# Optimization experiments

Hardware: AMD Instinct MI355X
Metric: run time of the kernel (lower is better)

## Reference

```python
import jax, jax.numpy as jnp
from jax import lax

D_MODEL = 1024
BATCH = 16
SEQ = 4096
DEPTH = 4

MIX_WIDTH = D_MODEL // 4
HEAD_DIM = 64
N_BRANCH = 4

A_WIDTH = MIX_WIDTH
A_GROUPS = A_WIDTH // HEAD_DIM
A_GROUP_DIM = A_WIDTH // A_GROUPS
A_CHUNK = 128

B_HEADS = MIX_WIDTH // HEAD_DIM
B_HEAD_DIM = HEAD_DIM
B_ROT_DIM = B_HEAD_DIM // 4
MOBA_BLOCK = 256
MOBA_TOPK = 3
MOBA_QBLK = 32

C_WIDTH = MIX_WIDTH
CONV_WIDTH = 3

D_HEADS = MIX_WIDTH // HEAD_DIM
D_NOPE = 64
D_ROPE = 32
D_V = 64
D_Q_LORA = 192
D_KV_LORA = 128
MLA_QBLK = 128

D_FF = 4 * D_MODEL
ROPE_THETA = 500000.0
NORM_EPS = 1e-6

SPLIT_SIZES = (A_WIDTH, A_WIDTH,
               B_HEADS * B_HEAD_DIM, B_HEADS * B_HEAD_DIM, B_HEADS * B_HEAD_DIM,
               C_WIDTH, C_WIDTH, C_WIDTH,
               D_Q_LORA, D_KV_LORA, D_ROPE,
               N_BRANCH * D_MODEL)
IN_COLS = (2 * A_WIDTH + 3 * B_HEADS * B_HEAD_DIM + 3 * C_WIDTH
           + D_Q_LORA + D_KV_LORA + D_ROPE + N_BRANCH * D_MODEL)


F32 = jnp.float32


def rms_norm(x, g):
    xf = x.astype(F32)
    y = xf * lax.rsqrt(jnp.mean(xf * xf, axis=-1, keepdims=True) + NORM_EPS)
    return (y * g.astype(F32)).astype(x.dtype)


def layer_norm(x, g, b):
    xf = x.astype(F32)
    mu = jnp.mean(xf, axis=-1, keepdims=True)
    xc = xf - mu
    var = jnp.mean(xc * xc, axis=-1, keepdims=True)
    return (xc * lax.rsqrt(var + 1e-5) * g.astype(F32) + b.astype(F32)).astype(x.dtype)


def rope_tables(dim, seq):
    inv = 1.0 / (ROPE_THETA ** (jnp.arange(0, dim, 2, dtype=F32) / dim))
    ang = jnp.arange(seq, dtype=F32)[:, None] * inv[None, :]
    return jnp.cos(ang), jnp.sin(ang)


def apply_rope(x, cos, sin):
    half = x.shape[-1] // 2
    x1 = x[..., :half].astype(F32)
    x2 = x[..., half:].astype(F32)
    c = cos[:, None, :]
    s = sin[:, None, :]
    return jnp.concatenate([x1 * c - x2 * s, x2 * c + x1 * s], axis=-1).astype(x.dtype)


def partial_rope(x, cos, sin):
    return jnp.concatenate([apply_rope(x[..., :B_ROT_DIM], cos, sin), x[..., B_ROT_DIM:]], axis=-1)


def split_columns(proj):
    parts = []
    start = 0
    for n in SPLIT_SIZES:
        parts.append(proj[..., start:start + n])
        start += n
    return parts


def chunked_sgu(u, v, ln_g, ln_b, w_s, b_s):
    bsz, s_len, _ = v.shape
    v = layer_norm(v, ln_g, ln_b)
    vc = v.reshape(bsz, s_len // A_CHUNK, A_CHUNK, A_GROUPS, A_GROUP_DIM)
    causal = jnp.arange(A_CHUNK)[:, None] >= jnp.arange(A_CHUNK)[None, :]
    w = jnp.where(causal[None], w_s, jnp.zeros((), w_s.dtype))
    sv = jnp.einsum('gts,bcsgd->bctgd', w, vc) + b_s.T[None, None, :, :, None]
    return u * sv.reshape(bsz, s_len, A_WIDTH)


def moba_attention(q, k, v):
    bsz, s_len, n_h, dh = q.shape
    s_pad = -(-s_len // MOBA_BLOCK) * MOBA_BLOCK
    pad = ((0, 0), (0, s_pad - s_len), (0, 0), (0, 0))
    qh = q.transpose(0, 2, 1, 3)
    kh = jnp.pad(k, pad).transpose(0, 2, 1, 3)
    vh = jnp.pad(v, pad).transpose(0, 2, 1, 3)
    nb = s_pad // MOBA_BLOCK
    n_cand = max(nb, MOBA_TOPK)
    kblk = kh.reshape(bsz, n_h, nb, MOBA_BLOCK, dh)
    vblk = vh.reshape(bsz, n_h, nb, MOBA_BLOCK, dh)
    kmean = jnp.mean(kblk.astype(F32), axis=3)
    scale = dh ** -0.5
    gather = jax.vmap(jax.vmap(lambda blocks, idx: blocks[idx]))
    kl = MOBA_TOPK * MOBA_BLOCK

    def step(i):
        q0 = i * MOBA_QBLK
        qb = lax.dynamic_slice_in_dim(qh, q0, MOBA_QBLK, axis=2)
        cur = q0 // MOBA_BLOCK
        gate = jnp.einsum('bhqd,bhnd->bhqn', qb.astype(F32), kmean)
        if n_cand > nb:
            gate = jnp.pad(gate, ((0, 0), (0, 0), (0, 0), (0, n_cand - nb)))
        gate = jnp.where(jnp.arange(n_cand) < cur, gate, -jnp.inf)
        _, idx = lax.top_k(gate, MOBA_TOPK)
        idx = jnp.minimum(idx, nb - 1)
        valid = jnp.arange(MOBA_TOPK) < cur
        ksel = gather(kblk, idx)
        vsel = gather(vblk, idx)
        s_sel = jnp.einsum('bhqd,bhqkld->bhqkl', qb, ksel, preferred_element_type=F32) * scale
        s_sel = jnp.where(valid[:, None], s_sel, -jnp.inf).reshape(bsz, n_h, MOBA_QBLK, kl)
        kown = lax.dynamic_slice_in_dim(kh, cur * MOBA_BLOCK, MOBA_BLOCK, axis=2)
        vown = lax.dynamic_slice_in_dim(vh, cur * MOBA_BLOCK, MOBA_BLOCK, axis=2)
        s_own = jnp.einsum('bhqd,bhld->bhql', qb, kown, preferred_element_type=F32) * scale
        qpos = q0 + jnp.arange(MOBA_QBLK)
        kpos = cur * MOBA_BLOCK + jnp.arange(MOBA_BLOCK)
        s_own = jnp.where(kpos[None, :] <= qpos[:, None], s_own, -jnp.inf)
        p = jax.nn.softmax(jnp.concatenate([s_sel, s_own], axis=-1), axis=-1)
        p_sel = p[..., :kl].reshape(bsz, n_h, MOBA_QBLK, MOBA_TOPK, MOBA_BLOCK).astype(v.dtype)
        p_own = p[..., kl:].astype(v.dtype)
        return (jnp.einsum('bhqkl,bhqkld->bhqd', p_sel, vsel)
                + jnp.einsum('bhql,bhld->bhqd', p_own, vown))

    outs = lax.map(step, jnp.arange(s_len // MOBA_QBLK))
    return outs.transpose(1, 0, 3, 2, 4).reshape(bsz, s_len, n_h * dh)


def short_conv_mixer(bg, cg, xin, w_conv):
    z = cg * xin
    z = lax.conv_general_dilated(z, w_conv[:, None, :], window_strides=(1,),
                                 padding=[(CONV_WIDTH - 1, 0)],
                                 dimension_numbers=('NWC', 'WIO', 'NWC'),
                                 feature_group_count=C_WIDTH)
    return bg * z


def mla_attention(cq, ckv, kr, q_norm_g, w_uq, kv_norm_g, w_ukv, cos, sin):
    bsz, s_len, _ = cq.shape
    q = jnp.einsum('bsr,rhe->bshe', rms_norm(cq, q_norm_g), w_uq)
    q_nope = q[..., :D_NOPE]
    q_rope = apply_rope(q[..., D_NOPE:], cos, sin)
    kv = jnp.einsum('bsr,rhe->bshe', rms_norm(ckv, kv_norm_g), w_ukv)
    k_nope = kv[..., :D_NOPE]
    v = kv[..., D_NOPE:]
    k_rope = apply_rope(kr[:, :, None, :], cos, sin)[:, :, 0, :]
    scale = (D_NOPE + D_ROPE) ** -0.5
    kpos = jnp.arange(s_len)

    def step(i):
        q0 = i * MLA_QBLK
        qn = lax.dynamic_slice_in_dim(q_nope, q0, MLA_QBLK, axis=1)
        qr = lax.dynamic_slice_in_dim(q_rope, q0, MLA_QBLK, axis=1)
        s = (jnp.einsum('bqhn,bkhn->bhqk', qn, k_nope, preferred_element_type=F32)
             + jnp.einsum('bqhr,bkr->bhqk', qr, k_rope, preferred_element_type=F32)) * scale
        qpos = q0 + jnp.arange(MLA_QBLK)
        s = jnp.where(kpos[None, :] <= qpos[:, None], s, -jnp.inf)
        p = jax.nn.softmax(s, axis=-1).astype(v.dtype)
        return jnp.einsum('bhqk,bkhd->bqhd', p, v)

    outs = lax.map(step, jnp.arange(s_len // MLA_QBLK))
    return outs.transpose(1, 0, 2, 3, 4).reshape(bsz, s_len, D_HEADS * D_V)


def hybrid_layer(x, g_pre_mix, w_in, a_ln_g, a_ln_b, a_w_s, a_b_s, c_w_conv,
                 d_q_norm_g, d_w_uq, d_kv_norm_g, d_w_ukv, w_branch, w_out, g_post_mix,
                 g_pre_mlp, w_mlp_in, w_mlp_out, g_post_mlp, cos_b, sin_b, cos_d, sin_d):
    bsz, s_len, _ = x.shape
    h = rms_norm(x, g_pre_mix)
    (a_u, a_v, b_q, b_k, b_v, c_b, c_c, c_x,
     d_cq, d_ckv, d_kr, gate_logits) = split_columns(h @ w_in)

    out_a = chunked_sgu(jax.nn.gelu(a_u), jax.nn.gelu(a_v), a_ln_g, a_ln_b, a_w_s, a_b_s)
    hs = (bsz, s_len, B_HEADS, B_HEAD_DIM)
    out_b = moba_attention(partial_rope(b_q.reshape(hs), cos_b, sin_b),
                           partial_rope(b_k.reshape(hs), cos_b, sin_b),
                           b_v.reshape(hs))
    out_c = short_conv_mixer(c_b, c_c, c_x, c_w_conv)
    out_d = mla_attention(d_cq, d_ckv, d_kr, d_q_norm_g, d_w_uq, d_kv_norm_g, d_w_ukv, cos_d, sin_d)

    gates = jax.nn.sigmoid(gate_logits.reshape(bsz, s_len, N_BRANCH, D_MODEL))
    branches = (out_a, out_b, out_c, out_d)
    merged = gates[:, :, 0, :] * (branches[0] @ w_branch[0])
    for i in range(1, N_BRANCH):
        merged = merged + gates[:, :, i, :] * (branches[i] @ w_branch[i])
    x = x + rms_norm(merged @ w_out, g_post_mix)

    h = rms_norm(x, g_pre_mlp)
    y = jnp.square(jax.nn.relu(h @ w_mlp_in)) @ w_mlp_out
    return x + rms_norm(y, g_post_mlp)


def setup_inputs(seed: int = 0) -> dict:
    key = jax.random.key(seed)
    ks = jax.random.split(key, 20)
    L = DEPTH

    def nrm(k, shape, fan_in):
        return jax.random.normal(k, shape, F32) * (fan_in ** -0.5)

    def gain(k, shape):
        return 1.0 + 0.05 * jax.random.normal(k, shape, F32)

    return {
        'x': jax.random.normal(ks[0], (BATCH, SEQ, D_MODEL), F32),
        'g_pre_mix': gain(ks[1], (L, D_MODEL)),
        'w_in': nrm(ks[2], (L, D_MODEL, IN_COLS), D_MODEL),
        'a_ln_g': gain(ks[3], (L, A_WIDTH)),
        'a_ln_b': 0.02 * jax.random.normal(ks[4], (L, A_WIDTH), F32),
        'a_w_s': nrm(ks[5], (L, A_GROUPS, A_CHUNK, A_CHUNK), A_CHUNK),
        'a_b_s': gain(ks[6], (L, A_GROUPS, A_CHUNK)),
        'c_w_conv': nrm(ks[7], (L, CONV_WIDTH, C_WIDTH), CONV_WIDTH),
        'd_q_norm_g': gain(ks[8], (L, D_Q_LORA)),
        'd_w_uq': nrm(ks[9], (L, D_Q_LORA, D_HEADS, D_NOPE + D_ROPE), D_Q_LORA),
        'd_kv_norm_g': gain(ks[10], (L, D_KV_LORA)),
        'd_w_ukv': nrm(ks[11], (L, D_KV_LORA, D_HEADS, D_NOPE + D_V), D_KV_LORA),
        'w_branch': nrm(ks[12], (L, N_BRANCH, MIX_WIDTH, D_MODEL), MIX_WIDTH),
        'w_out': nrm(ks[13], (L, D_MODEL, D_MODEL), D_MODEL),
        'g_post_mix': gain(ks[14], (L, D_MODEL)),
        'g_pre_mlp': gain(ks[15], (L, D_MODEL)),
        'w_mlp_in': nrm(ks[16], (L, D_MODEL, D_FF), D_MODEL),
        'w_mlp_out': nrm(ks[17], (L, D_FF, D_MODEL), D_FF),
        'g_post_mlp': gain(ks[18], (L, D_MODEL)),
    }


def reference(x, g_pre_mix, w_in, a_ln_g, a_ln_b, a_w_s, a_b_s, c_w_conv,
              d_q_norm_g, d_w_uq, d_kv_norm_g, d_w_ukv, w_branch, w_out, g_post_mix,
              g_pre_mlp, w_mlp_in, w_mlp_out, g_post_mlp):
    s_len = x.shape[1]
    cos_b, sin_b = rope_tables(B_ROT_DIM, s_len)
    cos_d, sin_d = rope_tables(D_ROPE, s_len)
    for l in range(DEPTH):
        x = hybrid_layer(x, g_pre_mix[l], w_in[l], a_ln_g[l], a_ln_b[l], a_w_s[l], a_b_s[l],
                         c_w_conv[l], d_q_norm_g[l], d_w_uq[l], d_kv_norm_g[l], d_w_ukv[l],
                         w_branch[l], w_out[l], g_post_mix[l], g_pre_mlp[l], w_mlp_in[l],
                         w_mlp_out[l], g_post_mlp[l], cos_b, sin_b, cos_d, sin_d)
    return x
```

## Files before the change

kernel.hip:

```cpp
#include <hip/hip_runtime.h>
#include <hip/hip_cooperative_groups.h>
#include <cstdio>
#include <cstdint>
#include <cmath>
namespace cg = cooperative_groups;

#define LAS __attribute__((address_space(3)))
typedef unsigned short bf16_t;
typedef short bf16x8 __attribute__((ext_vector_type(8)));
typedef short s16x4 __attribute__((ext_vector_type(4)));
typedef float f32x4 __attribute__((ext_vector_type(4)));
typedef float f32x2 __attribute__((ext_vector_type(2)));
typedef float f32x16 __attribute__((ext_vector_type(16)));
typedef unsigned u32x4 __attribute__((ext_vector_type(4)));
typedef unsigned u32x2 __attribute__((ext_vector_type(2)));
typedef __bf16 bf16x2_t __attribute__((ext_vector_type(2)));
#define DI __device__ __forceinline__

constexpr int T = 65536, DM = 1024, SEQ = 4096, NPANEL = 256, NL = 4, INC = 6496, DFF = 4096;
constexpr float EPS = 1e-6f;
constexpr float LOG2E = 1.4426950408889634f;
constexpr float C2M = 0.125f * LOG2E;
constexpr float C2D = 0.10206207261596575f * LOG2E;

// ... 8 lines not shown
constexpr size_t WS_KPART = WS_RSKV + 262144;
constexpr size_t WS_XB = WS_KPART + 524288;
constexpr size_t WS_P = WS_XB + (size_t)T * DM * 2;
constexpr size_t BUFB = 256ull * 256 * 2, PSTRIDE = 10 * BUFB;
constexpr size_t WS_U = WS_P + NPANEL * PSTRIDE;
constexpr size_t USTRIDE = PSTRIDE;
constexpr size_t WS_END = WS_U + NPANEL * USTRIDE;
constexpr size_t U_QD = 0, U_KD = 196608, U_VD = 327680;
constexpr size_t U_G = 0, U_M = 524288, U_MERGED = 786432;
enum { B_AU = 0, B_BQ = 1, B_CB = 2, B_CQ = 3, B_AV = 4, B_BK = 5, B_BV = 6, B_CC = 7, B_CX = 8, B_CKV = 9 };

constexpr int RING_BYTES = 131072, LDS_BYTES = 147456;

DI int opaque_tid() { int t = threadIdx.x; asm volatile("" : "+v"(t)); return t; }
DI unsigned cvtpk(float lo, float hi) { f32x2 v = {lo, hi}; bf16x2_t b = __builtin_convertvector(v, bf16x2_t); return __builtin_bit_cast(unsigned, b); }
DI float bf2f(short s) { return __uint_as_float(((unsigned)(unsigned short)s) << 16); }
DI float wave_sum(float v) {
#pragma unroll
    for (int o = 1; o < 64; o <<= 1) v += __shfl_xor(v, o);
    return v;
}
DI float gelu_tanh(float v) {
    const float z = 0.7978845608028654f * (v + 0.044715f * v * v * v);
    return v * __builtin_amdgcn_rcpf(1.f + __builtin_amdgcn_exp2f(-2.f * LOG2E * z));
}
DI float sigmoidf_(float v) { return __builtin_amdgcn_rcpf(1.f + __builtin_amdgcn_exp2f(-LOG2E * v)); }

namespace pg8 {
constexpr int BM = 256, BK = 64, HALF = 128, HTB = HALF * BK * 2;
DI int lds_byte(int r, int c) { const int st = (r >> 4) * 2 + (c >> 5), rr = r & 15, cc = c & 31, ob = rr * 64 + cc * 2; return st * 1024 + (ob ^ (((ob >> 9) & 1) << 5)); }
DI void stage_rc(int b, int& R, int& C) { const int st = b / 1024, sb = b % 1024, swz = sb ^ (((sb >> 9) & 1) << 5); R = (st >> 1) * 16 + swz / 64; C = (st & 1) * 32 + (swz % 64) / 2; }
DI int perm32(int rho) { const int n = rho >> 4, i = rho & 15; return 8 * (i >> 2) + 4 * n + (i & 3); }
struct Unit { int pm, pn; };
struct Gemm { const bf16_t* A; const bf16_t* Bt; int lda, ldb, K; };
struct Seq { int n, pm0, pms, pn0, pns;
    DI bool next(int i, Unit& u) const { if (i >= n) return false; u.pm = pm0 + i * pms; u.pn = pn0 + i * pns; return true; } };

template <class Epi>
DI void gemm_phase(LAS unsigned char* lds, const Gemm g, const Seq& S_in, const Epi& E) {
    Seq S = S_in; asm volatile("" : "+s"(S.n));
    const int tid = opaque_tid(), wid = __builtin_amdgcn_readfirstlane(tid >> 6), lane = tid & 63, wr = wid >> 2, wc = wid & 3, fr = lane & 15, fq = lane >> 4;
    int K = g.K; asm volatile("" : "+s"(K)); const int nt = K / BK;
    unsigned voffA[2], voffB[2];
#pragma unroll
    for (int i = 0; i < 2; ++i) { int R, C; stage_rc(tid * 16 + i * 8192, R, C); const int Rb = Epi::PERM ? ((R & ~31) + perm32(R & 31)) : R;
        voffA[i] = (unsigned)(R * g.lda + C) * 2u; voffB[i] = (unsigned)(Rb * g.ldb + C) * 2u; }
    const size_t kstep = (size_t)(BK * 2);
    const size_t hstepA = (size_t)HALF * g.lda * 2, hstepB = (size_t)HALF * g.ldb * 2;
    const size_t tstepA = 2 * hstepA, tstepB = 2 * hstepB;
    const unsigned ldsw = (unsigned)wid * 1024u;
    const int aoff = lds_byte(wr * 64 + fr, fq * 8), boff = lds_byte(wc * 32 + fr, fq * 8);
#define PG8_SA(b, h) (((b) * 2 + (h)) * HTB)
#define PG8_SB(b, h) ((4 + (b) * 2 + (h)) * HTB)
#define PG8_STAGE(bufoff, gbase, voff) do { _Pragma("unroll") for (int _i = 0; _i < 2; ++_i) \
        __builtin_amdgcn_global_load_lds((const unsigned*)((const char*)(gbase) + (voff)[_i]), (LAS unsigned*)(lds + (bufoff) + ldsw + _i * 8192), 16, 0, 0); } while (0)
#define PG8_LDA(dst, b, h) do { _Pragma("unroll") for (int m = 0; m < 4; ++m) _Pragma("unroll") for (int k = 0; k < 2; ++k) dst[m][k] = *(const LAS bf16x8*)(lds + PG8_SA(b, h) + aoff + m * 2048 + k * 1024); } while (0)
#define PG8_LDB(dst, b, h) do { _Pragma("unroll") for (int n = 0; n < 2; ++n) _Pragma("unroll") for (int k = 0; k < 2; ++k) dst[n][k] = *(const LAS bf16x8*)(lds + PG8_SB(b, h) + boff + n * 2048 + k * 1024); } while (0)
#define PG8_MMA(ai, bj, At, Bt) do { __builtin_amdgcn_s_setprio(1); _Pragma("unroll") for (int m = 0; m < 4; ++m) _Pragma("unroll") for (int n = 0; n < 2; ++n) _Pragma("unroll") for (int k = 0; k < 2; ++k) \
        acc[ai][bj][m][n] = __builtin_amdgcn_mfma_f32_16x16x32_bf16(Bt[n][k], At[m][k], acc[ai][bj][m][n], 0, 0, 0); __builtin_amdgcn_s_setprio(0); } while (0)
#define PG8_WAIT_V(n) asm volatile("s_waitcnt vmcnt(" #n ")" ::: "memory")
#define PG8_WAIT_L(n) asm volatile("s_waitcnt lgkmcnt(" #n ")" ::: "memory")
#define PG8_BAR __builtin_amdgcn_s_barrier()
#define PG8_SCHED __builtin_amdgcn_sched_barrier(0)
    Unit cur, nxt; int ui = 0;
    if (!S.next(0, cur)) return;
    f32x4 acc[2][2][4][2];
#pragma unroll
    for (int a = 0; a < 2; ++a)
#pragma unroll
        for (int b = 0; b < 2; ++b)
#pragma unroll
            for (int m = 0; m < 4; ++m)
#pragma unroll
                for (int n = 0; n < 2; ++n) acc[a][b][m][n] = (f32x4){0.f, 0.f, 0.f, 0.f};
    bf16x8 At[4][2], B0[2][2], B1[2][2];
    const char* cA = (const char*)g.A + (size_t)cur.pm * tstepA; const char* cB = (const char*)g.Bt + (size_t)cur.pn * tstepB;
    PG8_STAGE(PG8_SB(0, 0), cB, voffB); PG8_STAGE(PG8_SB(0, 1), cB + hstepB, voffB); PG8_STAGE(PG8_SA(0, 0), cA, voffA); PG8_STAGE(PG8_SA(0, 1), cA + hstepA, voffA);
    if (wr == 1) PG8_BAR;
    PG8_WAIT_V(2); PG8_BAR;
    PG8_STAGE(PG8_SB(1, 0), cB + kstep, voffB); PG8_STAGE(PG8_SA(1, 0), cA + kstep, voffA); PG8_STAGE(PG8_SB(1, 1), cB + hstepB + kstep, voffB);
    PG8_WAIT_V(6); PG8_BAR;
    for (;;) {
// ... 17 lines not shown
        if (wr == 0) PG8_BAR;
        E(acc, cur, wr, wc, fr, fq);
        if (!has_next) break;
#pragma unroll
        for (int a = 0; a < 2; ++a)
#pragma unroll
            for (int b = 0; b < 2; ++b)
#pragma unroll
                for (int m = 0; m < 4; ++m)
#pragma unroll
                    for (int n = 0; n < 2; ++n) acc[a][b][m][n] = (f32x4){0.f, 0.f, 0.f, 0.f};
        cur = nxt; cA = nA; cB = nB; ++ui;
        if (wr == 1) PG8_BAR;
    }
    PG8_WAIT_V(0);
    PG8_BAR;
#undef PG8_SA
#undef PG8_SB
#undef PG8_STAGE
#undef PG8_LDA
#undef PG8_LDB
#undef PG8_MMA
#undef PG8_WAIT_V
#undef PG8_WAIT_L
#undef PG8_BAR
#undef PG8_SCHED
}
}
using pg8::Unit;
typedef f32x4 Acc[2][2][4][2];

struct EpiInProj {
    static constexpr bool PERM = true;
    bf16_t* Pp; const float* rs; const float* cosb; const float* sinb; const float* cosd; const float* sind; float* kpart; int pos0;
    DI void operator()(const Acc& acc, const Unit& u, int wr, int wc, int fr, int fq) const {
        asm volatile("" : "+v"(fr), "+v"(fq));
        const int tile = u.pn; bf16_t* dst = Pp + (size_t)tile * 65536;
        const bool act = (tile == B_AU) || (tile == B_AV);
        const bool rope16 = ((tile == B_BQ) || (tile == B_BK)) && ((wc & 1) == 0);
        const float qs = (tile == B_BQ) ? C2M : 1.f;
        float csum[2][8];
#pragma unroll
        for (int bj = 0; bj < 2; ++bj)
#pragma unroll
            for (int e = 0; e < 8; ++e) csum[bj][e] = 0.f;
#pragma unroll
        for (int ai = 0; ai < 2; ++ai)
#pragma unroll
            for (int m = 0; m < 4; ++m) {
                const int row = ai * 128 + wr * 64 + m * 16 + fr; const float r = rs[row] * qs; const int pos = pos0 + row;
#pragma unroll
                for (int bj = 0; bj < 2; ++bj) {
                    const int c0 = bj * 128 + wc * 32 + fq * 8;
                    float v[8];
#pragma unroll
                    for (int e = 0; e < 8; ++e) v[e] = acc[ai][bj][m][e >> 2][e & 3] * r;
                    if (act) {
#pragma unroll
                        for (int e = 0; e < 8; ++e) v[e] = gelu_tanh(v[e]);
                    }
                    if (rope16) {
                        const f32x4 ca = *(const f32x4*)(cosb + pos * 8), cb2 = *(const f32x4*)(cosb + pos * 8 + 4);
                        const f32x4 sa = *(const f32x4*)(sinb + pos * 8), sb2 = *(const f32x4*)(sinb + pos * 8 + 4);
#pragma unroll
                        for (int e = 0; e < 8; ++e) { const float o = __shfl_xor(v[e], 16); const float c = e < 4 ? ca[e & 3] : cb2[e & 3], s = e < 4 ? sa[e & 3] : sb2[e & 3];
                            const float rot = (fq == 0) ? (v[e] * c - o * s) : (v[e] * c + o * s); if (fq < 2) v[e] = rot; }
                    }
                    if (tile == B_CKV && bj == 1 && wc == 0) {
                        const int ib = 8 * (fq & 1);
// ... 74 lines not shown
                    for (int e = 0; e < 8; ++e) v[e] = acc[ai][bj][m][e >> 2][e & 3] * r;
                    u32x4 w; w.x = cvtpk(v[0], v[1]); w.y = cvtpk(v[2], v[3]); w.z = cvtpk(v[4], v[5]); w.w = cvtpk(v[6], v[7]);
                    *(u32x4*)(dst + row * 256 + c0) = w;
                }
                asm volatile("" ::: "memory");
            }
    }
};
struct EpiG {
    static constexpr bool PERM = true;
    unsigned char* Gs; const float* rs;
    DI void operator()(const Acc& acc, const Unit& u, int wr, int wc, int fr, int fq) const {
        asm volatile("" : "+v"(fr), "+v"(fq));
        const int br = u.pn >> 2; u32x4* g = (u32x4*)(Gs + (size_t)br * 131072) + opaque_tid();
#pragma unroll
        for (int ai = 0; ai < 2; ++ai)
#pragma unroll
            for (int m = 0; m < 4; ++m) {
                const int row = ai * 128 + wr * 64 + m * 16 + fr; const float r = rs[row];
#pragma unroll
                for (int bj = 0; bj < 2; ++bj) {
                    float v[8];
#pragma unroll
                    for (int e = 0; e < 8; ++e) v[e] = sigmoidf_(acc[ai][bj][m][e >> 2][e & 3] * r);
                    u32x4 w; w.x = cvtpk(v[0], v[1]); w.y = cvtpk(v[2], v[3]); w.z = cvtpk(v[4], v[5]); w.w = cvtpk(v[6], v[7]);
                    g[((ai * 2 + bj) * 4 + m) * 512] = w;
                }
                asm volatile("" ::: "memory");
            }
    }
};
struct EpiY {
    static constexpr bool PERM = true;
    unsigned char* Gs; unsigned char* Ms; bf16_t* merged; int pnn;
    DI void operator()(const Acc& acc, const Unit& u, int wr, int wc, int fr, int fq) const {
        asm volatile("" : "+v"(fr), "+v"(fq));
        const int br = u.pm; const int tq = opaque_tid(); const u32x4* g = (const u32x4*)(Gs + (size_t)br * 131072) + tq; f32x4* ms = (f32x4*)Ms + tq;
#pragma unroll
        for (int ai = 0; ai < 2; ++ai)
#pragma unroll
            for (int m = 0; m < 4; ++m) {
                const int row = ai * 128 + wr * 64 + m * 16 + fr;
#pragma unroll
                for (int bj = 0; bj < 2; ++bj) {
                    const int k = (ai * 2 + bj) * 4 + m; const u32x4 gw = g[k * 512];
                    float gt[8]; gt[0] = __uint_as_float(gw.x << 16); gt[1] = __uint_as_float(gw.x & 0xffff0000u); gt[2] = __uint_as_float(gw.y << 16); gt[3] = __uint_as_float(gw.y & 0xffff0000u);
                    gt[4] = __uint_as_float(gw.z << 16); gt[5] = __uint_as_float(gw.z & 0xffff0000u); gt[6] = __uint_as_float(gw.w << 16); gt[7] = __uint_as_float(gw.w & 0xffff0000u);
                    f32x4 v0, v1;
#pragma unroll
                    for (int e = 0; e < 4; ++e) { v0[e] = acc[ai][bj][m][0][e] * gt[e]; v1[e] = acc[ai][bj][m][1][e] * gt[4 + e]; }
                    if (br > 0) { v0 += ms[(2 * k) * 512]; v1 += ms[(2 * k + 1) * 512]; }
                    if (br < 3) { ms[(2 * k) * 512] = v0; ms[(2 * k + 1) * 512] = v1; }
                    else { const int c0 = pnn * 256 + bj * 128 + wc * 32 + fq * 8;
                        u32x4 w; w.x = cvtpk(v0[0], v0[1]); w.y = cvtpk(v0[2], v0[3]); w.z = cvtpk(v1[0], v1[1]); w.w = cvtpk(v1[2], v1[3]);
                        *(u32x4*)(merged + row * 1024 + c0) = w; }
                }
                asm volatile("" ::: "memory");
            }
    }
};
struct EpiF32 {
    static constexpr bool PERM = false;
    float* Y; int accum;
    DI void operator()(const Acc& acc, const Unit& u, int wr, int wc, int fr, int fq) const {
        asm volatile("" : "+v"(fr), "+v"(fq));
#pragma unroll
        for (int ai = 0; ai < 2; ++ai)
#pragma unroll
            for (int m = 0; m < 4; ++m) {
                const int row = ai * 128 + wr * 64 + m * 16 + fr;
#pragma unroll
                for (int bj = 0; bj < 2; ++bj)
#pragma unroll
                    for (int n = 0; n < 2; ++n) { f32x4* p = (f32x4*)(Y + row * 1024 + u.pn * 256 + bj * 128 + wc * 32 + n * 16 + fq * 4);
                        f32x4 v = acc[ai][bj][m][n]; if (accum) v += *p; *p = v; }
                asm volatile("" ::: "memory");
            }
    }
};
struct EpiMlpIn {
    static constexpr bool PERM = true;
    bf16_t* Uo; const float* rs; int pn_base;
    DI void operator()(const Acc& acc, const Unit& u, int wr, int wc, int fr, int fq) const {
        asm volatile("" : "+v"(fr), "+v"(fq));
        const int ct = (u.pn - pn_base) * 256;
#pragma unroll
        for (int ai = 0; ai < 2; ++ai)
#pragma unroll
            for (int m = 0; m < 4; ++m) {
                const int row = ai * 128 + wr * 64 + m * 16 + fr; const float r = rs[row];
#pragma unroll
                for (int bj = 0; bj < 2; ++bj) {
                    const int c0 = ct + bj * 128 + wc * 32 + fq * 8; float v[8];
#pragma unroll
                    for (int e = 0; e < 8; ++e) { const float t = fmaxf(acc[ai][bj][m][e >> 2][e & 3] * r, 0.f); v[e] = t * t; }
                    u32x4 w; w.x = cvtpk(v[0], v[1]); w.y = cvtpk(v[2], v[3]); w.z = cvtpk(v[4], v[5]); w.w = cvtpk(v[6], v[7]);
                    *(u32x4*)(Uo + row * 2048 + c0) = w;
                }
                asm volatile("" ::: "memory");
            }
    }
};

DI int crow(int r, int hi) { return (r & 3) + 8 * (r >> 2) + 4 * hi; }
#define MFMA32(a, b, c) __builtin_amdgcn_mfma_f32_32x32x16_bf16((a), (b), (c), 0, 0, 0)
template <int DQK, bool MOBA>
DI void attn_unit(int b, int h, int qb, unsigned char* P, unsigned char* U, const float* kpart, LAS unsigned char* lds, int obuf) {
    constexpr int ND0 = DQK / 16, KSTR = DQK * 2 + 16, VSTR = 144;
    constexpr int L_K = 0, L_V = 13312, L_KM = 22528;
    constexpr float NEG = -1e30f;
    const int tid = opaque_tid(), lane = tid & 63, wid = __builtin_amdgcn_readfirstlane(tid >> 6), r = lane & 31, hh = lane >> 5;
    const int panel_q = b * 16 + qb;
    unsigned char* Pq = P + (size_t)panel_q * PSTRIDE; unsigned char* Uq = U + (size_t)panel_q * USTRIDE;
    const bf16_t* qrow = MOBA ? (const bf16_t*)(Pq + B_BQ * BUFB) + (32 * wid + r) * 256 + h * 64 : (const bf16_t*)(Uq + U_QD) + (32 * wid + r) * 384 + h * 96;
    bf16x8 qf[ND0];
#pragma unroll
    for (int d0 = 0; d0 < ND0; ++d0) qf[d0] = *(const bf16x8*)(qrow + 16 * d0 + 8 * hh);
// ... 223 lines not shown
    const double c = (qi == 0) ? cs : (qi == 1) ? -sn : (qi == 2) ? -cs : sn;
    s_out = (float)s; c_out = (float)c;
}

__global__ void __launch_bounds__(512, 2) hybrid_fwd(Params p) {
    extern __shared__ __attribute__((aligned(16))) unsigned char lds_raw[];
    LAS unsigned char* lds = (LAS unsigned char*)lds_raw;
    cg::grid_group grid = cg::this_grid();
    const int tid = threadIdx.x, lane = tid & 63, wid = __builtin_amdgcn_readfirstlane(tid >> 6);
    const int G = gridDim.x, bx = blockIdx.x;
    unsigned char* ws = p.ws;
    float* cosb = (float*)(ws + WS_TAB + TB_COSB); float* sinb = (float*)(ws + WS_TAB + TB_SINB);
    float* cosd = (float*)(ws + WS_TAB + TB_COSD); float* sind = (float*)(ws + WS_TAB + TB_SIND);
    float* rs0 = (float*)(ws + WS_RS0); float* rs1 = (float*)(ws + WS_RS1); float* rsq = (float*)(ws + WS_RSQ); float* rskv = (float*)(ws + WS_RSKV);
    float* kpart = (float*)(ws + WS_KPART);
    bf16_t* xb = (bf16_t*)(ws + WS_XB);
    unsigned char* Pb = ws + WS_P; unsigned char* Ub = ws + WS_U;

    {
        LAS float* scr = (LAS float*)(lds + wid * 16384);
        const int gw = bx * 8 + wid, NGW = G * 8;
        for (int l = 0; l < NL; ++l)
            for (int j = 0; j < 35; ++j) { const TJob t = get_job(p, l, j); const int nit = (t.kdst / 64) * (t.ndst / 32);
                for (int it = gw; it < nit; it += NGW) transpose_item(t, scr, it, lane); }
        const int gt = bx * 512 + tid, NGT = G * 512;
        for (int idx = gt; idx < NL * 65536; idx += NGT) { const int l = idx >> 16, e = idx & 65535, tt = (e >> 7) & 127, s = e & 127;
            const float v = (s <= tt) ? p.a_w_s[idx] : 0.f; ((bf16_t*)(ws + WS_W + (size_t)l * W_LAYER + OW_S))[e] = (bf16_t)(cvtpk(v, 0.f) & 0xffffu); }
        for (int idx = gt; idx < SEQ * 8; idx += NGT) { const int pos = idx >> 3, i = idx & 7; const float ang = (float)pos * p.invb[i]; float s, c; sincos_d(ang, s, c); cosb[idx] = c; sinb[idx] = s; }
        for (int idx = gt; idx < SEQ * 16; idx += NGT) { const int pos = idx >> 4, i = idx & 15; const float ang = (float)pos * p.invd[i]; float s, c; sincos_d(ang, s, c); cosd[idx] = c; sind[idx] = s; }
        for (int panel = bx; panel < NPANEL; panel += G) prep_panel(p.x + (size_t)panel * 256 * DM, xb + (size_t)panel * 256 * DM, rs0 + panel * 256, wid, lane);
    }
    grid.sync();

    for (int l = 0; l < NL; ++l) {
        unsigned char* wl = ws + WS_W + (size_t)l * W_LAYER;
        for (int panel = bx; panel < NPANEL; panel += G) {
            unsigned char* Pp = Pb + (size_t)panel * PSTRIDE; unsigned char* Up = Ub + (size_t)panel * USTRIDE;
            const int pos0 = (panel & 15) * 256;
            {
                pg8::Gemm g{xb, (const bf16_t*)(wl + OW_IN), 1024, 1024, 1024}; pg8::Seq S{10, panel, 0, 0, 1};
                EpiInProj E{(bf16_t*)Pp, rs0 + panel * 256, cosb, sinb, cosd, sind, kpart + (size_t)panel * 512, pos0};
                pg8::gemm_phase<EpiInProj>(lds, g, S, E);
            }
            {
                const int tq = opaque_tid(); const int row = tq >> 1, hf = tq & 1;
                const bf16_t* cq = (const bf16_t*)(Pp + B_CQ * BUFB) + row * 256 + hf * 96; float s = 0.f;
#pragma unroll
                for (int k = 0; k < 12; ++k) { const bf16x8 v = *(const bf16x8*)(cq + 8 * k);
#pragma unroll
                    for (int e = 0; e < 8; ++e) { const float f = bf2f(v[e]); s += f * f; } }
                s += __shfl_xor(s, 1);
                const bf16_t* ck = (const bf16_t*)(Pp + B_CKV * BUFB) + row * 256 + hf * 64; float s2 = 0.f;
#pragma unroll
                for (int k = 0; k < 8; ++k) { const bf16x8 v = *(const bf16x8*)(ck + 8 * k);
#pragma unroll
                    for (int e = 0; e < 8; ++e) { const float f = bf2f(v[e]); s2 += f * f; } }
                s2 += __shfl_xor(s2, 1);
                if (hf == 0) { rsq[panel * 256 + row] = 1.0f / sqrtf(s * (1.f / 192.f) + EPS); rskv[panel * 256 + row] = 1.0f / sqrtf(s2 * (1.f / 128.f) + EPS); }
                __syncthreads();
            }
            {
                pg8::Gemm g{(const bf16_t*)(Pp + B_CQ * BUFB), (const bf16_t*)(wl + OW_UQ), 256, 256, 256}; pg8::Seq S{2, 0, 0, 0, 1};
                EpiUpQ E{(bf16_t*)(Up + U_QD), rsq + panel * 256, cosd, sind, pos0};
                pg8::gemm_phase<EpiUpQ>(lds, g, S, E);
            }
            {
                pg8::Gemm g{(const bf16_t*)(Pp + B_CKV * BUFB), (const bf16_t*)(wl + OW_UKV), 256, 128, 128}; pg8::Seq S{2, 0, 0, 0, 1};
                EpiUpKV E{(bf16_t*)(Up + U_KD), (bf16_t*)(Up + U_VD), rskv + panel * 256};
                pg8::gemm_phase<EpiUpKV>(lds, g, S, E);
            }
            for (int c = 0; c < 2; ++c) {
                constexpr int VS = 272;
                {
                    const int tq = opaque_tid(); const int t = tq >> 2, part = tq & 3;
                    const bf16_t* vp = (const bf16_t*)(Pp + B_AV * BUFB) + (128 * c + t) * 256 + part * 64;
                    bf16x8 vv[8]; float s = 0.f, s2 = 0.f;
#pragma unroll
                    for (int k = 0; k < 8; ++k) { vv[k] = *(const bf16x8*)(vp + 8 * k);
#pragma unroll
                        for (int e = 0; e < 8; ++e) { const float f = bf2f(vv[k][e]); s += f; s2 += f * f; } }
                    s += __shfl_xor(s, 1); s += __shfl_xor(s, 2); s2 += __shfl_xor(s2, 1); s2 += __shfl_xor(s2, 2);
                    const float mean = s * (1.f / 256.f), var = fmaxf(s2 * (1.f / 256.f) - mean * mean, 0.f), rstd = 1.0f / sqrtf(var + 1e-5f);
                    const float* lg = p.a_ln_g + l * 256 + part * 64; const float* lb = p.a_ln_b + l * 256 + part * 64;
#pragma unroll
                    for (int k = 0; k < 8; ++k)
#pragma unroll
                        for (int e = 0; e < 8; ++e) { const int ch = part * 64 + 8 * k + e; const float f = (bf2f(vv[k][e]) - mean) * rstd * lg[8 * k + e] + lb[8 * k + e];
                            *(LAS unsigned short*)(lds + ch * VS + t * 2) = (unsigned short)(cvtpk(f, 0.f) & 0xffffu); }
                }
                __syncthreads();
                {
                    const int tq = opaque_tid(); const int lq = tq & 63; const int g4 = wid & 3, th = wid >> 2, r = lq & 31, hh = lq >> 5;
                    const bf16_t* Wg = (const bf16_t*)(wl + OW_S) + (size_t)g4 * 128 * 128;
                    const float* bs = p.a_b_s + (l * 4 + g4) * 128;
                    bf16_t* au = (bf16_t*)(Pp + B_AU * BUFB);
#pragma unroll
                    for (int tb = 0; tb < 2; ++tb) {
                        const int t0 = 64 * th + 32 * tb;
                        f32x16 a0, a1;
#pragma unroll
// ... 15 lines not shown
        }
        grid.sync();
        for (int panel = bx; panel < NPANEL; panel += G) {
            unsigned char* Pp = Pb + (size_t)panel * PSTRIDE; const int pos0 = (panel & 15) * 256;
            const float* wc = p.c_w_conv + l * 3 * 256;
            const int tqc = opaque_tid();
            for (int it = 0; it < 16; ++it) {
                const int item = it * 512 + tqc, row = item >> 5, ch = (item & 31) * 8; const int pos = pos0 + row;
                float z[3][8];
#pragma unroll
                for (int d = 0; d < 3; ++d) {
                    if (pos - d >= 0) { const int rr = row - d; const unsigned char* Pz = rr >= 0 ? Pp : Pp - PSTRIDE; const int ri = rr >= 0 ? rr : rr + 256;
                        const bf16x8 cc = *(const bf16x8*)((const bf16_t*)(Pz + B_CC * BUFB) + ri * 256 + ch), cx = *(const bf16x8*)((const bf16_t*)(Pz + B_CX * BUFB) + ri * 256 + ch);
#pragma unroll
                        for (int e = 0; e < 8; ++e) z[d][e] = bf2f(cc[e]) * bf2f(cx[e]); }
                    else {
#pragma unroll
                        for (int e = 0; e < 8; ++e) z[d][e] = 0.f; }
                }
                bf16_t* cbp = (bf16_t*)(Pp + B_CB * BUFB) + row * 256 + ch; const bf16x8 cb = *(const bf16x8*)cbp; float o[8];
#pragma unroll
                for (int e = 0; e < 8; ++e) o[e] = bf2f(cb[e]) * (wc[ch + e] * z[2][e] + wc[256 + ch + e] * z[1][e] + wc[512 + ch + e] * z[0][e]);
                u32x4 w; w.x = cvtpk(o[0], o[1]); w.y = cvtpk(o[2], o[3]); w.z = cvtpk(o[4], o[5]); w.w = cvtpk(o[6], o[7]);
                *(u32x4*)cbp = w;
            }
        }
        for (int v = bx; v < 256; v += G) {
            const int bh = v >> 2, s = v & 3, b = bh >> 2, h = bh & 3;
            for (int i = 0; i < 4; ++i) { const int qb = (i == 0) ? s : (i == 1) ? 7 - s : (i == 2) ? 8 + s : 15 - s;
                attn_unit<64, true>(b, h, qb, Pb, Ub, kpart, lds, B_BQ);
                attn_unit<96, false>(b, h, qb, Pb, Ub, kpart, lds, B_CQ); }
        }
        grid.sync();
        for (int panel = bx; panel < NPANEL; panel += G) {
            unsigned char* Pp = Pb + (size_t)panel * PSTRIDE; unsigned char* Up = Ub + (size_t)panel * USTRIDE;
            for (int pnn = 0; pnn < 4; ++pnn) {
                {
                    pg8::Gemm g{xb, (const bf16_t*)(wl + OW_G), 1024, 1024, 1024}; pg8::Seq S{4, panel, 0, pnn, 4};
                    EpiG E{Up + U_G, rs0 + panel * 256};
                    pg8::gemm_phase<EpiG>(lds, g, S, E);
                }
                {
                    pg8::Gemm g{(const bf16_t*)Pp, (const bf16_t*)(wl + OW_B), 256, 256, 256}; pg8::Seq S{4, 0, 1, pnn, 4};
                    EpiY E{Up + U_G, Up + U_M, (bf16_t*)(Up + U_MERGED), pnn};
                    pg8::gemm_phase<EpiY>(lds, g, S, E);
                }
            }
            {
                pg8::Gemm g{(const bf16_t*)(Up + U_MERGED), (const bf16_t*)(wl + OW_OUT), 1024, 1024, 1024}; pg8::Seq S{4, 0, 0, 0, 1};
                EpiF32 E{(float*)Pp, 0};
                pg8::gemm_phase<EpiF32>(lds, g, S, E);
            }
            float* xo = p.out + (size_t)panel * 256 * DM;
            norm_step((const float*)Pp, (l == 0) ? p.x + (size_t)panel * 256 * DM : xo, xo, xb + (size_t)panel * 256 * DM, rs1 + panel * 256, p.g_post_mix + l * DM, wid, lane);
            __syncthreads();
            for (int hf = 0; hf < 2; ++hf) {
                {
                    pg8::Gemm g{xb, (const bf16_t*)(wl + OW_1), 1024, 1024, 1024}; pg8::Seq S{8, panel, 0, hf * 8, 1};
                    EpiMlpIn E{(bf16_t*)Up, rs1 + panel * 256, hf * 8};
                    pg8::gemm_phase<EpiMlpIn>(lds, g, S, E);
                }
                {
                    pg8::Gemm g{(const bf16_t*)Up, (const bf16_t*)(wl + OW_2) + hf * 2048, 2048, 4096, 2048}; pg8::Seq S{4, 0, 0, 0, 1};
                    EpiF32 E{(float*)Pp, hf};
                    pg8::gemm_phase<EpiF32>(lds, g, S, E);
                }
            }
            norm_step((const float*)Pp, xo, xo, xb + (size_t)panel * 256 * DM, rs0 + panel * 256, p.g_post_mlp + l * DM, wid, lane);
            __syncthreads();
        }
    }
}

extern "C" void kernel_launch(void* const* d_in, const int* in_sizes, int n_in, void* d_out, int out_size, void* d_ws, size_t ws_size, hipStream_t stream) {
    static int grid = 0;
    if (grid == 0) {
        if (n_in != 19 || out_size != T * DM || ws_size < WS_END) { fprintf(stderr, "kernel_launch: unexpected shapes (n_in %d out %d ws %zu need %zu)\n", n_in, out_size, ws_size, (size_t)WS_END); grid = -1; return; }
        int dev = 0, cus = 0, per_cu = 0;
        hipGetDevice(&dev); hipDeviceGetAttribute(&cus, hipDeviceAttributeMultiprocessorCount, dev);
        hipFuncSetAttribute((const void*)hybrid_fwd, hipFuncAttributeMaxDynamicSharedMemorySize, LDS_BYTES);
        hipOccupancyMaxActiveBlocksPerMultiprocessor(&per_cu, (const void*)hybrid_fwd, 512, LDS_BYTES);
        if (per_cu < 1) per_cu = 1;
        (void)hipGetLastError();
        grid = cus * per_cu; if (grid > 256) grid = 256;
    }
    if (grid < 0) return;
    Params p{};
    const float** pp = (const float**)&p;
    for (int i = 0; i < 19; ++i) pp[i] = (const float*)d_in[i];
    p.out = (float*)d_out; p.ws = (unsigned char*)d_ws;
    for (int i = 0; i < 8; ++i) p.invb[i] = 1.0f / powf(500000.0f, (float)(2 * i) / 16.0f);
    for (int i = 0; i < 16; ++i) p.invd[i] = 1.0f / powf(500000.0f, (float)(2 * i) / 32.0f);
    void* args[] = {&p};
    hipError_t e = hipLaunchCooperativeKernel((const void*)hybrid_fwd, dim3(grid), dim3(512), args, LDS_BYTES, stream);
    if (e != hipSuccess) fprintf(stderr, "cooperative launch failed: %s (grid %d)\n", hipGetErrorString(e), grid);
}
```

Before: 17.09 ms.

## Distribute per-panel GEMMs across 8-block groups with interleaved tile work

Replaces the one-block-per-panel loop for the input projection, gate/branch, output projection and MLP GEMMs with groups of 8 blocks that split each group of 8 panels' tiles among their members. Each phase is separated by grid-wide syncs, and the Seq/Gemm descriptors gain panel-stride addressing so that epilogues find per-panel buffers. The aim is to have co-scheduled blocks share weight tiles in L2, since neighbouring blocks now work on the same weight columns, and to balance work better. The cost is many more grid.sync barriers per layer, plus a per-block scratch area for the gate buffers.

```diff
diff --git a/kernel.hip b/kernel.hip
--- a/kernel.hip
+++ b/kernel.hip
@@ -64,9 +64,10 @@
 DI void stage_rc(int b, int& R, int& C) { const int st = b / 1024, sb = b % 1024, swz = sb ^ (((sb >> 9) & 1) << 5); R = (st >> 1) * 16 + swz / 64; C = (st & 1) * 32 + (swz % 64) / 2; }
 DI int perm32(int rho) { const int n = rho >> 4, i = rho & 15; return 8 * (i >> 2) + 4 * n + (i & 3); }
 struct Unit { int pm, pn; };
-struct Gemm { const bf16_t* A; const bf16_t* Bt; int lda, ldb, K; };
-struct Seq { int n, pm0, pms, pn0, pns;
-    DI bool next(int i, Unit& u) const { if (i >= n) return false; u.pm = pm0 + i * pms; u.pn = pn0 + i * pns; return true; } };
+struct Gemm { const bf16_t* A; const bf16_t* Bt; int lda, ldb, K; size_t astride; };
+struct Seq { int n, q0, qs, nper, pm0, pmpl, pmr, pn0, pnpl, pnr;
+    DI bool next(int i, Unit& u) const { if (i >= n) return false; const int q = q0 + i * qs, pl = q / nper, r = q - pl * nper;
+        u.pm = pm0 + pl * pmpl + r * pmr; u.pn = pn0 + pl * pnpl + r * pnr; return true; } };
 
 template <class Epi>
 DI void gemm_phase(LAS unsigned char* lds, const Gemm g, const Seq& S_in, const Epi& E) {
@@ -79,7 +80,7 @@
         voffA[i] = (unsigned)(R * g.lda + C) * 2u; voffB[i] = (unsigned)(Rb * g.ldb + C) * 2u; }
     const size_t kstep = (size_t)(BK * 2);
     const size_t hstepA = (size_t)HALF * g.lda * 2, hstepB = (size_t)HALF * g.ldb * 2;
-    const size_t tstepA = 2 * hstepA, tstepB = 2 * hstepB;
+    const size_t tstepA = g.astride, tstepB = 2 * hstepB;
     const unsigned ldsw = (unsigned)wid * 1024u;
     const int aoff = lds_byte(wr * 64 + fr, fq * 8), boff = lds_byte(wc * 32 + fr, fq * 8);
 #define PG8_SA(b, h) (((b) * 2 + (h)) * HTB)
@@ -163,9 +164,10 @@
 
 struct EpiInProj {
     static constexpr bool PERM = true;
-    bf16_t* Pp; const float* rs; const float* cosb; const float* sinb; const float* cosd; const float* sind; float* kpart; int pos0;
+    unsigned char* Pb_; const float* rs0_; const float* cosb; const float* sinb; const float* cosd; const float* sind; float* kpart_;
     DI void operator()(const Acc& acc, const Unit& u, int wr, int wc, int fr, int fq) const {
         asm volatile("" : "+v"(fr), "+v"(fq));
+        const int panel = u.pm; bf16_t* Pp = (bf16_t*)(Pb_ + (size_t)panel * PSTRIDE); const float* rs = rs0_ + panel * 256; float* kpart = kpart_ + (size_t)panel * 512; const int pos0 = (panel & 15) * 256;
         const int tile = u.pn; bf16_t* dst = Pp + (size_t)tile * 65536;
         const bool act = (tile == B_AU) || (tile == B_AV);
         const bool rope16 = ((tile == B_BQ) || (tile == B_BK)) && ((wc & 1) == 0);
@@ -306,10 +308,10 @@
 };
 struct EpiY {
     static constexpr bool PERM = true;
-    unsigned char* Gs; unsigned char* Ms; bf16_t* merged; int pnn;
+    unsigned char* Gs; unsigned char* Ms; bf16_t* merged; int pnn; int brbase;
     DI void operator()(const Acc& acc, const Unit& u, int wr, int wc, int fr, int fq) const {
         asm volatile("" : "+v"(fr), "+v"(fq));
-        const int br = u.pm; const int tq = opaque_tid(); const u32x4* g = (const u32x4*)(Gs + (size_t)br * 131072) + tq; f32x4* ms = (f32x4*)Ms + tq;
+        const int br = u.pm - brbase; const int tq = opaque_tid(); const u32x4* g = (const u32x4*)(Gs + (size_t)br * 131072) + tq; f32x4* ms = (f32x4*)Ms + tq;
 #pragma unroll
         for (int ai = 0; ai < 2; ++ai)
 #pragma unroll
@@ -335,9 +337,10 @@
 };
 struct EpiF32 {
     static constexpr bool PERM = false;
-    float* Y; int accum;
+    float* Yb; int accum;
     DI void operator()(const Acc& acc, const Unit& u, int wr, int wc, int fr, int fq) const {
         asm volatile("" : "+v"(fr), "+v"(fq));
+        float* Y = Yb + (size_t)u.pm * (PSTRIDE / 4);
 #pragma unroll
         for (int ai = 0; ai < 2; ++ai)
 #pragma unroll
@@ -354,9 +357,10 @@
 };
 struct EpiMlpIn {
     static constexpr bool PERM = true;
-    bf16_t* Uo; const float* rs; int pn_base;
+    unsigned char* Ub_; const float* rs1_; int pn_base;
     DI void operator()(const Acc& acc, const Unit& u, int wr, int wc, int fr, int fq) const {
         asm volatile("" : "+v"(fr), "+v"(fq));
+        bf16_t* Uo = (bf16_t*)(Ub_ + (size_t)u.pm * USTRIDE); const float* rs = rs1_ + u.pm * 256;
         const int ct = (u.pn - pn_base) * 256;
 #pragma unroll
         for (int ai = 0; ai < 2; ++ai)
@@ -646,16 +650,21 @@
     }
     grid.sync();
 
+    const int NG = G >> 3, gid0 = (G == 256) ? ((bx & 7) * 4 + (bx >> 6)) : (bx >> 3), mem = (G == 256) ? ((bx >> 3) & 7) : (bx & 7);
+    const bool ingrp = (bx < NG * 8);
+    unsigned char* Uw = Ub + (size_t)bx * USTRIDE;
     for (int l = 0; l < NL; ++l) {
         unsigned char* wl = ws + WS_W + (size_t)l * W_LAYER;
-        for (int panel = bx; panel < NPANEL; panel += G) {
+        if (ingrp) for (int gq = gid0; gq < 32; gq += NG) {
+            pg8::Gemm g{xb, (const bf16_t*)(wl + OW_IN), 1024, 1024, 1024, (size_t)256 * 1024 * 2}; pg8::Seq S{10, mem, 8, 10, gq * 8, 1, 0, 0, 0, 1};
+            EpiInProj E{Pb, rs0, cosb, sinb, cosd, sind, kpart};
+            pg8::gemm_phase<EpiInProj>(lds, g, S, E);
+        }
+        grid.sync();
+        if (ingrp) for (int gq = gid0; gq < 32; gq += NG) {
+            const int panel = gq * 8 + mem;
             unsigned char* Pp = Pb + (size_t)panel * PSTRIDE; unsigned char* Up = Ub + (size_t)panel * USTRIDE;
             const int pos0 = (panel & 15) * 256;
-            {
-                pg8::Gemm g{xb, (const bf16_t*)(wl + OW_IN), 1024, 1024, 1024}; pg8::Seq S{10, panel, 0, 0, 1};
-                EpiInProj E{(bf16_t*)Pp, rs0 + panel * 256, cosb, sinb, cosd, sind, kpart + (size_t)panel * 512, pos0};
-                pg8::gemm_phase<EpiInProj>(lds, g, S, E);
-            }
             {
                 const int tq = opaque_tid(); const int row = tq >> 1, hf = tq & 1;
                 const bf16_t* cq = (const bf16_t*)(Pp + B_CQ * BUFB) + row * 256 + hf * 96; float s = 0.f;
@@ -674,12 +683,12 @@
                 __syncthreads();
             }
             {
-                pg8::Gemm g{(const bf16_t*)(Pp + B_CQ * BUFB), (const bf16_t*)(wl + OW_UQ), 256, 256, 256}; pg8::Seq S{2, 0, 0, 0, 1};
+                pg8::Gemm g{(const bf16_t*)(Pp + B_CQ * BUFB), (const bf16_t*)(wl + OW_UQ), 256, 256, 256, 0}; pg8::Seq S{2, 0, 1, 2, 0, 0, 0, 0, 0, 1};
                 EpiUpQ E{(bf16_t*)(Up + U_QD), rsq + panel * 256, cosd, sind, pos0};
                 pg8::gemm_phase<EpiUpQ>(lds, g, S, E);
             }
             {
-                pg8::Gemm g{(const bf16_t*)(Pp + B_CKV * BUFB), (const bf16_t*)(wl + OW_UKV), 256, 128, 128}; pg8::Seq S{2, 0, 0, 0, 1};
+                pg8::Gemm g{(const bf16_t*)(Pp + B_CKV * BUFB), (const bf16_t*)(wl + OW_UKV), 256, 128, 128, 0}; pg8::Seq S{2, 0, 1, 2, 0, 0, 0, 0, 0, 1};
                 EpiUpKV E{(bf16_t*)(Up + U_KD), (bf16_t*)(Up + U_VD), rskv + panel * 256};
                 pg8::gemm_phase<EpiUpKV>(lds, g, S, E);
             }
@@ -761,43 +770,51 @@
                 attn_unit<96, false>(b, h, qb, Pb, Ub, kpart, lds, B_CQ); }
         }
         grid.sync();
+        if (ingrp) for (int gq = gid0; gq < 32; gq += NG)
+            for (int q = mem; q < 32; q += 8) {
+                const int panel = gq * 8 + (q >> 2), pnn = q & 3;
+                {
+                    pg8::Gemm g{xb, (const bf16_t*)(wl + OW_G), 1024, 1024, 1024, (size_t)256 * 1024 * 2}; pg8::Seq S{4, 0, 1, 4, panel, 0, 0, pnn, 0, 4};
+                    EpiG E{Uw + U_G, rs0 + panel * 256};
+                    pg8::gemm_phase<EpiG>(lds, g, S, E);
+                }
+                {
+                    pg8::Gemm g{(const bf16_t*)Pb, (const bf16_t*)(wl + OW_B), 256, 256, 256, BUFB}; pg8::Seq S{4, 0, 1, 4, panel * 10, 0, 1, pnn, 0, 4};
+                    EpiY E{Uw + U_G, Uw + U_M, (bf16_t*)(Ub + (size_t)panel * USTRIDE + U_MERGED), pnn, panel * 10};
+                    pg8::gemm_phase<EpiY>(lds, g, S, E);
+                }
+            }
+        grid.sync();
+        if (ingrp) for (int gq = gid0; gq < 32; gq += NG) {
+            pg8::Gemm g{(const bf16_t*)(Ub + U_MERGED), (const bf16_t*)(wl + OW_OUT), 1024, 1024, 1024, USTRIDE}; pg8::Seq S{4, mem, 8, 4, gq * 8, 1, 0, 0, 0, 1};
+            EpiF32 E{(float*)Pb, 0};
+            pg8::gemm_phase<EpiF32>(lds, g, S, E);
+        }
+        grid.sync();
         for (int panel = bx; panel < NPANEL; panel += G) {
-            unsigned char* Pp = Pb + (size_t)panel * PSTRIDE; unsigned char* Up = Ub + (size_t)panel * USTRIDE;
-            for (int pnn = 0; pnn < 4; ++pnn) {
-                {
-                    pg8::Gemm g{xb, (const bf16_t*)(wl + OW_G), 1024, 1024, 1024}; pg8::Seq S{4, panel, 0, pnn, 4};
-                    EpiG E{Up + U_G, rs0 + panel * 256};
-                    pg8::gemm_phase<EpiG>(lds, g, S, E);
-                }
-                {
-                    pg8::Gemm g{(const bf16_t*)Pp, (const bf16_t*)(wl + OW_B), 256, 256, 256}; pg8::Seq S{4, 0, 1, pnn, 4};
-                    EpiY E{Up + U_G, Up + U_M, (bf16_t*)(Up + U_MERGED), pnn};
-                    pg8::gemm_phase<EpiY>(lds, g, S, E);
-                }
-            }
-            {
-                pg8::Gemm g{(const bf16_t*)(Up + U_MERGED), (const bf16_t*)(wl + OW_OUT), 1024, 1024, 1024}; pg8::Seq S{4, 0, 0, 0, 1};
-                EpiF32 E{(float*)Pp, 0};
+            float* xo = p.out + (size_t)panel * 256 * DM;
+            norm_step((const float*)(Pb + (size_t)panel * PSTRIDE), (l == 0) ? p.x + (size_t)panel * 256 * DM : xo, xo, xb + (size_t)panel * 256 * DM, rs1 + panel * 256, p.g_post_mix + l * DM, wid, lane);
+        }
+        grid.sync();
+        for (int hf = 0; hf < 2; ++hf) {
+            if (ingrp) for (int gq = gid0; gq < 32; gq += NG) {
+                pg8::Gemm g{xb, (const bf16_t*)(wl + OW_1), 1024, 1024, 1024, (size_t)256 * 1024 * 2}; pg8::Seq S{8, mem, 8, 8, gq * 8, 1, 0, hf * 8, 0, 1};
+                EpiMlpIn E{Ub, rs1, hf * 8};
+                pg8::gemm_phase<EpiMlpIn>(lds, g, S, E);
+            }
+            grid.sync();
+            if (ingrp) for (int gq = gid0; gq < 32; gq += NG) {
+                pg8::Gemm g{(const bf16_t*)Ub, (const bf16_t*)(wl + OW_2) + hf * 2048, 2048, 4096, 2048, USTRIDE}; pg8::Seq S{4, mem, 8, 4, gq * 8, 1, 0, 0, 0, 1};
+                EpiF32 E{(float*)Pb, hf};
                 pg8::gemm_phase<EpiF32>(lds, g, S, E);
             }
+            grid.sync();
+        }
+        for (int panel = bx; panel < NPANEL; panel += G) {
             float* xo = p.out + (size_t)panel * 256 * DM;
-            norm_step((const float*)Pp, (l == 0) ? p.x + (size_t)panel * 256 * DM : xo, xo, xb + (size_t)panel * 256 * DM, rs1 + panel * 256, p.g_post_mix + l * DM, wid, lane);
-            __syncthreads();
-            for (int hf = 0; hf < 2; ++hf) {
-                {
-                    pg8::Gemm g{xb, (const bf16_t*)(wl + OW_1), 1024, 1024, 1024}; pg8::Seq S{8, panel, 0, hf * 8, 1};
-                    EpiMlpIn E{(bf16_t*)Up, rs1 + panel * 256, hf * 8};
-                    pg8::gemm_phase<EpiMlpIn>(lds, g, S, E);
-                }
-                {
-                    pg8::Gemm g{(const bf16_t*)Up, (const bf16_t*)(wl + OW_2) + hf * 2048, 2048, 4096, 2048}; pg8::Seq S{4, 0, 0, 0, 1};
-                    EpiF32 E{(float*)Pp, hf};
-                    pg8::gemm_phase<EpiF32>(lds, g, S, E);
-                }
-            }
-            norm_step((const float*)Pp, xo, xo, xb + (size_t)panel * 256 * DM, rs0 + panel * 256, p.g_post_mlp + l * DM, wid, lane);
-            __syncthreads();
-        }
+            norm_step((const float*)(Pb + (size_t)panel * PSTRIDE), xo, xo, xb + (size_t)panel * 256 * DM, rs0 + panel * 256, p.g_post_mlp + l * DM, wid, lane);
+        }
+        grid.sync();
     }
 }
 
```

Result: faster. 16.44 ms (-3.8%).
